# Performance work log

Measured on AMD Instinct MI355X. Metric: run time of the kernel, lower is better.

## Reference

```python
import math
import jax, jax.numpy as jnp
from jax import lax

D_MODEL = 1024
BATCH = 8
SEQ = 4096
DEPTH = 2

GRID_W = 64
CTX_LEN = 256
N_EVEN = (DEPTH + 1) // 2
N_ODD = DEPTH // 2
EPS = 1e-6

NA_HEADS = 8
NA_HEAD_DIM = 64
D_A = NA_HEADS * NA_HEAD_DIM
NA_WIN_H_MAX = 8
NA_WIN_W = 16
D_B = 512
CONV_WIDTH = 31
D_IN_AB = 3 * D_A + 2 * D_B
ML_HEADS = 8
ML_QK_DIM = 64
ML_V_DIM = 128
D_CQK = ML_HEADS * ML_QK_DIM
D_CV = ML_HEADS * ML_V_DIM
ML_SHORT_CONV = 5
ML_CHUNK = 128
D_IN_C = 2 * D_CQK + 2 * D_CV + 4 * ML_HEADS
ROPE_BASE = 10000.0
D_FF = ((math.ceil(8 * D_MODEL / 3) + 255) // 256) * 256


def rms_norm(x, g):
    xf = x.astype(jnp.float32)
    y = xf * lax.rsqrt(jnp.mean(xf * xf, axis=-1, keepdims=True) + EPS)
    return (y * g.astype(jnp.float32)).astype(x.dtype)


def layer_norm(x, g, b):
    xf = x.astype(jnp.float32)
    mu = jnp.mean(xf, axis=-1, keepdims=True)
    var = jnp.mean(jnp.square(xf - mu), axis=-1, keepdims=True)
    y = (xf - mu) * lax.rsqrt(var + EPS)
    return (y * g.astype(jnp.float32) + b.astype(jnp.float32)).astype(x.dtype)


def modulate(x, g, shift, scale):
    return rms_norm(x, g) * (1 + scale) + shift


def depthwise_conv(x, w, b):
    width = w.shape[0]
    pad = width // 2
    y = lax.conv_general_dilated(x, w[:, None, :].astype(x.dtype), window_strides=(1,),
                                 padding=[(pad, width - 1 - pad)],
                                 dimension_numbers=('NWC', 'WIO', 'NWC'),
                                 feature_group_count=x.shape[-1])
    return y + b


def rope_1d(xa, pos):
    nf = xa.shape[-1] // 2
    inv = ROPE_BASE ** (-jnp.arange(nf, dtype=jnp.float32) / nf)
    ang = pos.astype(jnp.float32)[:, None] * inv[None, :]
    cos = jnp.cos(ang)[None, :, None, :]
    sin = jnp.sin(ang)[None, :, None, :]
    x1 = xa[..., :nf].astype(jnp.float32)
    x2 = xa[..., nf:].astype(jnp.float32)
    return jnp.concatenate([x1 * cos - x2 * sin, x1 * sin + x2 * cos], axis=-1).astype(xa.dtype)


def axial_rope(x, row_pos, col_pos):
    half = x.shape[-1] // 2
    return jnp.concatenate([rope_1d(x[..., :half], row_pos), rope_1d(x[..., half:], col_pos)], axis=-1)


def swiglu(h, w_gate, w_up, w_down):
    return (jax.nn.silu(h @ w_gate) * (h @ w_up)) @ w_down


def neighbourhood_attention(q, k, v, k_ctx, v_ctx, rpb):
    B, T, H, dh = q.shape
    rows = T // GRID_W
    win_h = min(NA_WIN_H_MAX, rows)
    n_loc = win_h * NA_WIN_W
    qg = q.reshape(B, rows, GRID_W, H, dh)
    kg = k.reshape(B, rows, GRID_W, H, dh)
    vg = v.reshape(B, rows, GRID_W, H, dh)
    col = jnp.arange(GRID_W)
    c0 = jnp.clip(col - NA_WIN_W // 2, 0, GRID_W - NA_WIN_W)
    col_idx = c0[:, None] + jnp.arange(NA_WIN_W)[None, :]
    col_rel = col_idx - col[:, None] + (NA_WIN_W - 1)
    rpb_cols = rpb[:, :, col_rel]

    def row_block(r):
        r0 = jnp.clip(r - win_h // 2, 0, rows - win_h)
        q_r = lax.dynamic_index_in_dim(qg, r, axis=1, keepdims=False)
        k_rows = lax.dynamic_slice_in_dim(kg, r0, win_h, axis=1)
        v_rows = lax.dynamic_slice_in_dim(vg, r0, win_h, axis=1)
        k_win = k_rows[:, :, col_idx]
        v_win = v_rows[:, :, col_idx]
        s_loc = jnp.einsum('bchd,bacwhd->bhcaw', q_r, k_win).astype(jnp.float32)
        row_rel = r0 + jnp.arange(win_h) - r + (NA_WIN_H_MAX - 1)
        bias = jnp.take(rpb_cols, row_rel, axis=1).transpose(0, 2, 1, 3)
        s_loc = (s_loc + bias[None].astype(jnp.float32)).reshape(B, H, GRID_W, n_loc)
        s_ctx = jnp.einsum('bchd,bnhd->bhcn', q_r, k_ctx).astype(jnp.float32)
        p = jax.nn.softmax(jnp.concatenate([s_loc, s_ctx], axis=-1), axis=-1).astype(v.dtype)
        p_loc = p[..., :n_loc].reshape(B, H, GRID_W, win_h, NA_WIN_W)
        p_ctx = p[..., n_loc:]
        return (jnp.einsum('bhcaw,bacwhd->bchd', p_loc, v_win)
                + jnp.einsum('bhcn,bnhd->bchd', p_ctx, v_ctx))

    o = lax.map(row_block, jnp.arange(rows))
    return o.transpose(1, 0, 2, 3, 4).reshape(B, T, H * dh)


def na_conv_mixer(h_lat, h_ctx, w_in, q_g, k_g, rpb, conv_w, conv_b, ln_g, ln_b, w_out, ctx_out):
    def project(h):
        B, T, _ = h.shape
        q, k, v, u, gt = jnp.split(h @ w_in, [D_A, 2 * D_A, 3 * D_A, 3 * D_A + D_B], axis=-1)
        heads = lambda a: a.reshape(B, T, NA_HEADS, NA_HEAD_DIM)
        q = rms_norm(heads(q), q_g) * NA_HEAD_DIM ** -0.5
        k = rms_norm(heads(k), k_g)
        return q, k, heads(v), u * jax.nn.sigmoid(gt)

    def conv_module(glu):
        y = depthwise_conv(glu, conv_w, conv_b)
        return jax.nn.silu(layer_norm(y, ln_g, ln_b))

    qc, kc, vc, glu_c = project(h_ctx)
    ql, kl, vl, glu_l = project(h_lat)
    att_lat = neighbourhood_attention(ql, kl, vl, kc, vc, rpb)
    out_lat = jnp.concatenate([att_lat, conv_module(glu_l)], axis=-1) @ w_out
    out_ctx = None
    if ctx_out:
        B, N = qc.shape[:2]
        s = jnp.einsum('bnhd,bmhd->bhnm', qc, kc).astype(jnp.float32)
        p = jax.nn.softmax(s, axis=-1).astype(vc.dtype)
        att_c = jnp.einsum('bhnm,bmhd->bnhd', p, vc).reshape(B, N, D_A)
        out_ctx = jnp.concatenate([att_c, conv_module(glu_c)], axis=-1) @ w_out
    return out_lat, out_ctx


def mlstm_chunkwise(q, k, v, ig, lf, state, return_h):
    B, H, T, dk = q.shape
    L = min(ML_CHUNK, T)
    nc = T // L

    def chunks(a):
        a = a.astype(jnp.float32).reshape(a.shape[:2] + (nc, L) + a.shape[3:])
        return jnp.moveaxis(a, 2, 0)

    causal = jnp.tril(jnp.ones((L, L), dtype=bool))

    def step(carry, xs):
        S, n, m = carry
        qc, kc, vc, igc, lfc = xs
        b = jnp.cumsum(lfc, axis=-1)
        b_end = b[..., -1]
        w_end = b_end[..., None] - b + igc
        m_new = jnp.maximum(b_end + m, jnp.max(w_end, axis=-1))
        decay = jnp.exp(b_end + m - m_new)
        wk = jnp.exp(w_end - m_new[..., None])
        S_new = decay[..., None, None] * S + jnp.einsum('bhl,bhlk,bhlv->bhkv', wk, kc, vc)
        n_new = decay[..., None] * n + jnp.einsum('bhl,bhlk->bhk', wk, kc)
        if not return_h:
            return (S_new, n_new, m_new), None
        g = b + m[..., None]
        dmat = jnp.where(causal, b[..., :, None] - b[..., None, :] + igc[..., None, :], -jnp.inf)
        m_q = jnp.maximum(g, jnp.max(dmat, axis=-1))
        p = jnp.exp(dmat - m_q[..., None]) * jnp.einsum('bhik,bhjk->bhij', qc, kc)
        inter = jnp.exp(g - m_q)
        num = inter[..., None] * jnp.einsum('bhik,bhkv->bhiv', qc, S) + jnp.einsum('bhij,bhjv->bhiv', p, vc)
        den = inter * jnp.einsum('bhik,bhk->bhi', qc, n) + jnp.sum(p, axis=-1)
        h = num / jnp.maximum(jnp.abs(den), jnp.exp(-m_q))[..., None]
        return (S_new, n_new, m_new), h

    carry, h = lax.scan(step, state, (chunks(q), chunks(k), chunks(v), chunks(ig), chunks(lf)))
    if return_h:
        h = jnp.moveaxis(h, 0, 2).reshape(B, H, T, -1)
    return h, carry


def mlstm_mixer(h_lat, h_ctx, w_in, conv_w, conv_b, gate_b, norm_g, w_out, row_pos, col_pos, ctx_out):
    def project(h, use_rope):
        B, T, _ = h.shape
        qk, v, o, gates = jnp.split(h @ w_in, [2 * D_CQK, 2 * D_CQK + D_CV, 2 * D_CQK + 2 * D_CV], axis=-1)
        qk = jax.nn.silu(depthwise_conv(qk, conv_w, conv_b))
        q, k = jnp.split(qk, 2, axis=-1)
        q = q.reshape(B, T, ML_HEADS, ML_QK_DIM) * ML_QK_DIM ** -0.5
        k = k.reshape(B, T, ML_HEADS, ML_QK_DIM)
        if use_rope:
            q = axial_rope(q, row_pos, col_pos)
            k = axial_rope(k, row_pos, col_pos)
        v = v.reshape(B, T, ML_HEADS, ML_V_DIM)
        heads = lambda a: jnp.transpose(a, (0, 2, 1, 3))
        g = jnp.transpose(gates.astype(jnp.float32) + gate_b.astype(jnp.float32), (0, 2, 1))
        ig_f, ig_b, fg_f, fg_b = jnp.split(g, 4, axis=1)
        return (heads(q), heads(k), heads(v), o, ig_f, ig_b,
                jax.nn.log_sigmoid(fg_f), jax.nn.log_sigmoid(fg_b))

    rev = lambda a: jnp.flip(a, axis=2)
    qc, kc, vc, oc, igf_c, igb_c, lff_c, lfb_c = project(h_ctx, False)
    ql, kl, vl, ol, igf_l, igb_l, lff_l, lfb_l = project(h_lat, True)
    B, H = ql.shape[:2]
    zero = (jnp.zeros((B, H, ML_QK_DIM, ML_V_DIM), jnp.float32),
            jnp.zeros((B, H, ML_QK_DIM), jnp.float32),
            jnp.zeros((B, H), jnp.float32))
    hcf, st_f = mlstm_chunkwise(qc, kc, vc, igf_c, lff_c, zero, ctx_out)
    hcb, st_b = mlstm_chunkwise(rev(qc), rev(kc), rev(vc), rev(igb_c), rev(lfb_c), zero, ctx_out)
    hlf, _ = mlstm_chunkwise(ql, kl, vl, igf_l, lff_l, st_f, True)
    hlb, _ = mlstm_chunkwise(rev(ql), rev(kl), rev(vl), rev(igb_l), rev(lfb_l), st_b, True)

    def finish(h, o):
        Bh, Hh, T, dv = h.shape
        h = rms_norm(jnp.transpose(h, (0, 2, 1, 3)), norm_g.reshape(Hh, dv)).reshape(Bh, T, Hh * dv)
        return (h.astype(o.dtype) * jax.nn.sigmoid(o)) @ w_out

    out_lat = finish(hlf + rev(hlb), ol)
    out_ctx = finish(hcf + rev(hcb), oc) if ctx_out else None
    return out_lat, out_ctx


def setup_inputs(seed: int = 0) -> dict:
    key = jax.random.key(seed)
    ks = iter(jax.random.split(key, 40))
    nrm = lambda shape, s: jax.random.normal(next(ks), shape, jnp.float32) * s
    D = D_MODEL
    inp = {}
    inp['x'] = nrm((BATCH, SEQ, D), 1.0)
    inp['c'] = nrm((BATCH, D), 1.0)
    inp['ctx'] = nrm((BATCH, CTX_LEN, D), 1.0)
    inp['c_ctx'] = nrm((D,), 1.0)
    inp['ada_w'] = nrm((DEPTH, D, 6 * D), 0.5 * D ** -0.5)
    inp['ada_b'] = nrm((DEPTH, 6 * D), 0.02)
    inp['norm_mix_g'] = 1.0 + nrm((DEPTH, D), 0.02)
    inp['norm_ffn_g'] = 1.0 + nrm((DEPTH, D), 0.02)
    inp['ffn_w_gate'] = nrm((DEPTH, D, D_FF), D ** -0.5)
    inp['ffn_w_up'] = nrm((DEPTH, D, D_FF), D ** -0.5)
    inp['ffn_w_down'] = nrm((DEPTH, D_FF, D), D_FF ** -0.5)
    inp['ab_w_in'] = nrm((N_EVEN, D, D_IN_AB), D ** -0.5)
    inp['na_q_norm_g'] = 1.0 + nrm((N_EVEN, NA_HEAD_DIM), 0.02)
    inp['na_k_norm_g'] = 1.0 + nrm((N_EVEN, NA_HEAD_DIM), 0.02)
    inp['na_rpb'] = nrm((N_EVEN, NA_HEADS, 2 * NA_WIN_H_MAX - 1, 2 * NA_WIN_W - 1), 0.1)
    inp['conv_w'] = nrm((N_EVEN, CONV_WIDTH, D_B), CONV_WIDTH ** -0.5)
    inp['conv_b'] = nrm((N_EVEN, D_B), 0.02)
    inp['conv_ln_g'] = 1.0 + nrm((N_EVEN, D_B), 0.02)
    inp['conv_ln_b'] = nrm((N_EVEN, D_B), 0.02)
    inp['ab_w_out'] = nrm((N_EVEN, D_A + D_B, D), (D_A + D_B) ** -0.5)
    inp['ml_w_in'] = nrm((N_ODD, D, D_IN_C), D ** -0.5)
    inp['ml_conv_w'] = nrm((N_ODD, ML_SHORT_CONV, 2 * D_CQK), ML_SHORT_CONV ** -0.5)
    inp['ml_conv_b'] = nrm((N_ODD, 2 * D_CQK), 0.02)
# ... rest of the reference not shown
```

## Files before the change

kernel.hip:

```cpp
#include <hip/hip_runtime.h>
#include <hip/hip_cooperative_groups.h>
#include <cstdio>
#include <cstdint>
namespace cg = cooperative_groups;
#ifndef REPMASK
#define REPMASK 0
#endif

namespace pg8 {
#define PG8_LAS __attribute__((address_space(3)))
typedef unsigned short bf16_t;
typedef short bf16x8 __attribute__((ext_vector_type(8)));
typedef float f32x4 __attribute__((ext_vector_type(4)));
typedef unsigned u32x4 __attribute__((ext_vector_type(4)));
typedef unsigned u32x2 __attribute__((ext_vector_type(2)));
constexpr int BM = 256, BK = 64, HALF = 128, HTB = HALF * BK * 2  , STAGE_BYTES = 8 * HTB, NXCD = 8, WGM = 4;

__host__ __device__ __forceinline__ int lds_byte(int r, int c) { const int st = (r >> 4) * 2 + (c >> 5), rr = r & 15, cc = c & 31, ob = rr * 64 + cc * 2; return st * 1024 + (ob ^ (((ob >> 9) & 1) << 5)); }
__host__ __device__ __forceinline__ void stage_rc(int b, int& R, int& C) { const int st = b / 1024, sb = b % 1024, swz = sb ^ (((sb >> 9) & 1) << 5); R = (st >> 1) * 16 + swz / 64; C = (st & 1) * 32 + (swz % 64) / 2; }
__host__ __device__ __forceinline__ int perm32(int rho) { const int n = rho >> 4, i = rho & 15; return 8 * (i >> 2) + 4 * n + (i & 3); }

struct Unit { int pm, pn; };
struct Gemm { const bf16_t* A; const bf16_t* Bt; int M, N, K; };

struct StaticOrder {
    int nM, nN, nwg, G, c;
    __host__ __device__ void init(int M, int N, int G_, int c_) { nM = M / BM; nN = N / BM; nwg = nM * nN; G = G_; c = c_; }
    __host__ __device__ bool next(int i, Unit& u) const {
        const long L = (long)i * G + c; if (L >= nwg) return false;
        int wgid = (int)L; { const int q = nwg / NXCD, r = nwg % NXCD, xcd = wgid % NXCD, off = wgid / NXCD; wgid = (xcd < r ? xcd * (q + 1) : r * (q + 1) + (xcd - r) * q) + off; }
        const int nig = WGM * nN, gid = wgid / nig, fm = gid * WGM, gsz = (nM - fm) < WGM ? (nM - fm) : WGM;
        u.pm = fm + ((wgid % nig) % gsz); u.pn = (wgid % nig) / gsz; return true;
    }
    __device__ __forceinline__ void a_ready(const Unit&) const {}
    __device__ __forceinline__ void done(const Unit&) const {}
};


struct OneUnit { int pm, pn, valid;
    __device__ __forceinline__ bool next(int i, Unit& u) const { if (i != 0 || !valid) return false; u.pm = pm; u.pn = pn; return true; }
    __device__ __forceinline__ void a_ready(const Unit&) const {}
    __device__ __forceinline__ void done(const Unit&) const {} };
struct XcdPanels { int x, j, nb, P, PL, pm0, pmx, nN;
    __device__ __forceinline__ bool next(int i, Unit& u) const {
        const int t = i * nb + j; if (j < 0 || t >= P * nN) return false;
        int grp = t / (2 * nN), r = t - grp * 2 * nN; const int gsz = (P - 2 * grp) >= 2 ? 2 : 1;
        const int idx = 2 * grp + (gsz == 2 ? (r & 1) : 0); u.pn = gsz == 2 ? (r >> 1) : r;
        u.pm = idx < PL ? pm0 + x * PL + idx : pmx + x; return true; }
    __device__ __forceinline__ void a_ready(const Unit&) const {}
    __device__ __forceinline__ void done(const Unit&) const {} };

__device__ __forceinline__ unsigned cvt_pk_bf16(float lo, float hi) { unsigned r; asm volatile("v_cvt_pk_bf16_f32 %0, %1, %2" : "=v"(r) : "v"(lo), "v"(hi)); return r; }
__device__ __forceinline__ u32x4 pack8(const f32x4 v0, const f32x4 v1) { u32x4 w; w.x = cvt_pk_bf16(v0[0], v0[1]); w.y = cvt_pk_bf16(v0[2], v0[3]); w.z = cvt_pk_bf16(v1[0], v1[1]); w.w = cvt_pk_bf16(v1[2], v1[3]); return w; }
__device__ __forceinline__ float fast_sigmoid(float x) { return __builtin_amdgcn_rcpf(1.0f + __expf(-x)); }

struct EpiStore {
    static constexpr bool PERM = true, AFTER_DRAIN = false;
    bf16_t* O; int ldc;
    __device__ __forceinline__ void operator()(const f32x4 (&acc)[2][2][4][2], const Unit& u, int wr, int wc, int fr, int fq) const {
        const int row0 = u.pm * BM + wr * 64 + fr, col0 = u.pn * BM + wc * 32 + 8 * fq;
#pragma unroll
        for (int ai = 0; ai < 2; ++ai)
#pragma unroll
            for (int m = 0; m < 4; ++m) { bf16_t* rowp = O + (size_t)(row0 + ai * HALF + m * 16) * ldc + col0;
#pragma unroll
                for (int bj = 0; bj < 2; ++bj) *(u32x4*)(rowp + bj * HALF) = pack8(acc[ai][bj][m][0], acc[ai][bj][m][1]); }
    }
};
struct EpiResid {
    static constexpr bool PERM = true, AFTER_DRAIN = false;
    const bf16_t* res_lat; const bf16_t* res_ctx; float* out; const float* gate;
    __device__ __forceinline__ void operator()(const f32x4 (&acc)[2][2][4][2], const Unit& u, int wr, int wc, int fr, int fq) const {
        const int base = u.pm * BM; const int bb = base < 32768 ? (base >> 12) : 8; const bf16_t* res = base < 32768 ? res_lat : res_ctx;
        const int row0 = base + wr * 64 + fr, col0 = u.pn * BM + wc * 32 + 8 * fq;
        f32x4 gv[2][2];
#pragma unroll
        for (int bj = 0; bj < 2; ++bj)
#pragma unroll
            for (int n = 0; n < 2; ++n) gv[bj][n] = *(const f32x4*)(gate + (size_t)bb * 6144 + col0 + bj * HALF + 4 * n);
#pragma unroll
        for (int ai = 0; ai < 2; ++ai)
#pragma unroll
            for (int m = 0; m < 4; ++m) { const size_t ro = (size_t)(row0 + ai * HALF + m * 16) * 1024 + col0;
#pragma unroll
                for (int bj = 0; bj < 2; ++bj)
#pragma unroll
                    for (int n = 0; n < 2; ++n) { const size_t ix = ro + bj * HALF + 4 * n; const u32x2 rw = *(const u32x2*)(res + ix);
                        const f32x4 r = {__builtin_bit_cast(float, rw.x << 16), __builtin_bit_cast(float, rw.x & 0xffff0000u), __builtin_bit_cast(float, rw.y << 16), __builtin_bit_cast(float, rw.y & 0xffff0000u)};
                        *(f32x4*)(out + ix) = r + gv[bj][n] * acc[ai][bj][m][n]; } }
    }
};
struct EpiSwiGLU {
    static constexpr bool PERM = true, AFTER_DRAIN = false;
    bf16_t* O; int ldc;
    __device__ __forceinline__ void operator()(const f32x4 (&acc)[2][2][4][2], const Unit& u, int wr, int wc, int fr, int fq) const {
        const int row0 = u.pm * BM + wr * 64 + fr, col0 = u.pn * HALF + wc * 32 + 8 * fq;
#pragma unroll
        for (int ai = 0; ai < 2; ++ai)
#pragma unroll
            for (int m = 0; m < 4; ++m) {
                f32x4 o[2];
#pragma unroll
                for (int n = 0; n < 2; ++n)
#pragma unroll
                    for (int e = 0; e < 4; ++e) { const float g = acc[ai][0][m][n][e], up = acc[ai][1][m][n][e]; o[n][e] = g * fast_sigmoid(g) * up; }
                *(u32x4*)(O + (size_t)(row0 + ai * HALF + m * 16) * ldc + col0) = pack8(o[0], o[1]);
            }
    }
};
struct EpiMlIn {
    static constexpr bool PERM = true, AFTER_DRAIN = false;
    bf16_t* O; float* gates; const float* gate_b;
    __device__ __forceinline__ void operator()(const f32x4 (&acc)[2][2][4][2], const Unit& u, int wr, int wc, int fr, int fq) const {
        const int row0 = u.pm * BM + wr * 64 + fr;
        if (u.pn < 12) {
            const int col0 = u.pn * BM + wc * 32 + 8 * fq;
#pragma unroll
            for (int ai = 0; ai < 2; ++ai)
#pragma unroll
                for (int m = 0; m < 4; ++m) { bf16_t* rowp = O + (size_t)(row0 + ai * HALF + m * 16) * 3072 + col0;
#pragma unroll
                    for (int bj = 0; bj < 2; ++bj) *(u32x4*)(rowp + bj * HALF) = pack8(acc[ai][bj][m][0], acc[ai][bj][m][1]); }
        } else if (wc == 0) {
            const int col0 = 8 * fq;
#pragma unroll
            for (int ai = 0; ai < 2; ++ai)
#pragma unroll
                for (int m = 0; m < 4; ++m)
#pragma unroll
                    for (int n = 0; n < 2; ++n) { f32x4 v = acc[ai][0][m][n] + *(const f32x4*)(gate_b + col0 + 4 * n);
                        if (col0 >= 16) {
#pragma unroll
                            for (int e = 0; e < 4; ++e) { const float x = v[e]; v[e] = fminf(x, 0.f) - log1pf(__expf(-fabsf(x))); } }
                        *(f32x4*)(gates + (size_t)(row0 + ai * HALF + m * 16) * 32 + col0 + 4 * n) = v; }
        }
    }
};


template <bool RES_BF16> struct EpiResid2 {
    static constexpr bool PERM = true, AFTER_DRAIN = false;
    const void* res_lat; const void* res_ctx; bf16_t* out; const float* gate; const float* gm; bf16_t* A2; float* rss;
    __device__ __forceinline__ void operator()(const f32x4 (&acc)[2][2][4][2], const Unit& u, int wr, int wc, int fr, int fq) const {
        const int base = u.pm * BM; const int bb = base < 32768 ? (base >> 12) : 8; const void* res = base < 32768 ? res_lat : res_ctx;
        const int row0 = base + wr * 64 + fr, col0 = u.pn * BM + wc * 32 + 8 * fq;
        f32x4 gv[2][2], gmv[2][2];
#pragma unroll
        for (int bj = 0; bj < 2; ++bj)
#pragma unroll
            for (int n = 0; n < 2; ++n) { gv[bj][n] = *(const f32x4*)(gate + (size_t)bb * 6144 + col0 + bj * HALF + 4 * n); gmv[bj][n] = *(const f32x4*)(gm + (size_t)bb * 1024 + col0 + bj * HALF + 4 * n); }
#pragma unroll
        for (int ai = 0; ai < 2; ++ai)
#pragma unroll
            for (int m = 0; m < 4; ++m) { const int row = row0 + ai * HALF + m * 16; const size_t ro = (size_t)row * 1024 + col0; float ss = 0.f;
#pragma unroll
                for (int bj = 0; bj < 2; ++bj) { f32x4 r[2];
                    if constexpr (RES_BF16) { const u32x4 rw = *(const u32x4*)((const bf16_t*)res + ro + bj * HALF);
                        r[0] = (f32x4){__builtin_bit_cast(float, rw.x << 16), __builtin_bit_cast(float, rw.x & 0xffff0000u), __builtin_bit_cast(float, rw.y << 16), __builtin_bit_cast(float, rw.y & 0xffff0000u)};
                        r[1] = (f32x4){__builtin_bit_cast(float, rw.z << 16), __builtin_bit_cast(float, rw.z & 0xffff0000u), __builtin_bit_cast(float, rw.w << 16), __builtin_bit_cast(float, rw.w & 0xffff0000u)}; }
                    else { r[0] = *(const f32x4*)((const float*)res + ro + bj * HALF); r[1] = *(const f32x4*)((const float*)res + ro + bj * HALF + 4); }
                    f32x4 o[2];
#pragma unroll
                    for (int n = 0; n < 2; ++n) { o[n] = r[n] + gv[bj][n] * acc[ai][bj][m][n]; ss += (o[n][0] * o[n][0] + o[n][1] * o[n][1]) + (o[n][2] * o[n][2] + o[n][3] * o[n][3]); }
                    *(u32x4*)(out + ro + bj * HALF) = pack8(o[0], o[1]);
                    *(u32x4*)(A2 + ro + bj * HALF) = pack8(o[0] * gmv[bj][0], o[1] * gmv[bj][1]); }
                ss += __shfl_xor(ss, 16); ss += __shfl_xor(ss, 32);
                if (fq == 0) (void)__hip_atomic_fetch_add(rss + row, ss, __ATOMIC_RELAXED, __HIP_MEMORY_SCOPE_AGENT); }
    }
};
struct EpiSwiGLU2 {
    static constexpr bool PERM = true, AFTER_DRAIN = false;
    bf16_t* O; int ldc; const float* rss; const float* shw; int ldn;
    __device__ __forceinline__ void operator()(const f32x4 (&acc)[2][2][4][2], const Unit& u, int wr, int wc, int fr, int fq) const {
        const int base = u.pm * BM; const int bb = base < 32768 ? (base >> 12) : 8;
        const int row0 = base + wr * 64 + fr, col0 = u.pn * HALF + wc * 32 + 8 * fq, bcol0 = u.pn * BM + wc * 32 + 8 * fq;
        f32x4 sg[2], su[2];
#pragma unroll
        for (int n = 0; n < 2; ++n) { sg[n] = *(const f32x4*)(shw + (size_t)bb * ldn + bcol0 + 4 * n); su[n] = *(const f32x4*)(shw + (size_t)bb * ldn + bcol0 + HALF + 4 * n); }
#pragma unroll
        for (int ai = 0; ai < 2; ++ai)
#pragma unroll
            for (int m = 0; m < 4; ++m) { const int row = row0 + ai * HALF + m * 16; const float rstd = rsqrtf(rss[row] * (1.f / 1024.f) + 1e-6f);
                f32x4 o[2];
#pragma unroll
                for (int n = 0; n < 2; ++n)
#pragma unroll
                    for (int e = 0; e < 4; ++e) { const float g = acc[ai][0][m][n][e] * rstd + sg[n][e], up = acc[ai][1][m][n][e] * rstd + su[n][e]; o[n][e] = g * fast_sigmoid(g) * up; }
                *(u32x4*)(O + (size_t)row * ldc + col0) = pack8(o[0], o[1]);
            }
    }
};
struct EpiMlIn2 {
    static constexpr bool PERM = true, AFTER_DRAIN = false;
    bf16_t* O; float* gates; const float* gate_b; const float* rss; const float* shw;
    __device__ __forceinline__ void operator()(const f32x4 (&acc)[2][2][4][2], const Unit& u, int wr, int wc, int fr, int fq) const {
        const int base = u.pm * BM; const int bb = base < 32768 ? (base >> 12) : 8;
        const int row0 = base + wr * 64 + fr;
        if (u.pn < 12) {
            const int col0 = u.pn * BM + wc * 32 + 8 * fq;
            f32x4 sv[2][2];
#pragma unroll
            for (int bj = 0; bj < 2; ++bj)
#pragma unroll
                for (int n = 0; n < 2; ++n) sv[bj][n] = *(const f32x4*)(shw + (size_t)bb * 3328 + col0 + bj * HALF + 4 * n);
#pragma unroll
            for (int ai = 0; ai < 2; ++ai)
#pragma unroll
                for (int m = 0; m < 4; ++m) { const int row = row0 + ai * HALF + m * 16; const float rstd = rsqrtf(rss[row] * (1.f / 1024.f) + 1e-6f); bf16_t* rowp = O + (size_t)row * 3072 + col0;
#pragma unroll
                    for (int bj = 0; bj < 2; ++bj) *(u32x4*)(rowp + bj * HALF) = pack8(acc[ai][bj][m][0] * rstd + sv[bj][0], acc[ai][bj][m][1] * rstd + sv[bj][1]); }
        } else if (wc == 0) {
            const int col0 = 8 * fq;
#pragma unroll
            for (int ai = 0; ai < 2; ++ai)
#pragma unroll
                for (int m = 0; m < 4; ++m) { const int row = row0 + ai * HALF + m * 16; const float rstd = rsqrtf(rss[row] * (1.f / 1024.f) + 1e-6f);
#pragma unroll
// ... 200 lines not shown
        const int drow0 = kind == 0 ? n0 : ((n0 >> 7) * 256 + (kind == 2 ? 128 : 0) + (n0 & 127));
        const int c = lane & 7;
#pragma unroll
        for (int j = 0; j < 4; ++j) { const int n = (lane >> 3) + 8 * j; const LAS float* s = scr + (8 * c) * 33 + n;
            u32x4 o; o.x = pk2(s[0 * 33], s[1 * 33]); o.y = pk2(s[2 * 33], s[3 * 33]); o.z = pk2(s[4 * 33], s[5 * 33]); o.w = pk2(s[6 * 33], s[7 * 33]);
            *(u32x4*)(WT + (size_t)(drow0 + n) * K + k0 + 8 * c) = o; }
        asm volatile("s_waitcnt lgkmcnt(0)" ::: "memory");
    }
    start = (start + items) % NGW;
}

__device__ __forceinline__ void phase_prologue(const Params& p, LAS unsigned char* lds, int tid, int lane, int wave) {
    unsigned char* ws = p.ws;
    const int gw = blockIdx.x * NWAVES + wave, NGW = gridDim.x * NWAVES;
    LAS float* scr = (LAS float*)(lds + wave * 8704);
    int start = 0;
    transpose_matrix(p.in[11], D, NAB, (bf16*)(ws + WS_W_ABIN), 0, scr, gw, NGW, lane, start);
    __syncthreads();
    LAS float* sv = (LAS float*)lds;
    LAS float* part = (LAS float*)(lds + 40960);
    for (int i = tid; i < 9 * 1024; i += NTHR) { const float c = i < 8192 ? p.in[1][i] : p.in[3][i - 8192]; sv[i] = silu_f(c); }
    __syncthreads();
    float* mod = (float*)(ws + WS_MOD);
    for (int item = blockIdx.x; item < 192; item += gridDim.x) {
        const int l = item / 96, cgp = item % 96, col = cgp * 64 + lane;
        const float* W = p.in[4] + (size_t)l * D * 6144 + col;
        float a[9];
#pragma unroll
        for (int b = 0; b < 9; ++b) a[b] = 0.f;
#pragma unroll 16
        for (int k = wave * 128; k < wave * 128 + 128; ++k) { const float wv = W[(size_t)k * 6144];
#pragma unroll
            for (int b = 0; b < 9; ++b) a[b] += sv[b * 1024 + k] * wv; }
#pragma unroll
        for (int b = 0; b < 9; ++b) part[(wave * 9 + b) * 64 + lane] = a[b];
        __syncthreads();
        for (int i = tid; i < 576; i += NTHR) { const int b = i >> 6, ln = i & 63; float s = 0.f;
#pragma unroll
            for (int w = 0; w < 8; ++w) s += part[(w * 9 + b) * 64 + ln];
            mod[(size_t)(l * 9 + b) * 6144 + cgp * 64 + ln] = s + p.in[5][l * 6144 + cgp * 64 + ln]; }
        __syncthreads();
    }
}


__device__ __forceinline__ void phase_aux(const Params& p, LAS unsigned char* lds, int tid, int lane, int wave) {
    unsigned char* ws = p.ws; const float* mod = (const float*)(ws + WS_MOD);
    const int gt = blockIdx.x * NTHR + tid, NGT = gridDim.x * NTHR;
    const int gw = blockIdx.x * NWAVES + wave, NGW = gridDim.x * NWAVES;
    float* rss = (float*)(ws + WS_RSS); for (int i = gt; i < 3 * MT; i += NGT) rss[i] = 0.f;
    float* gm = (float*)(ws + WS_GM);
    for (int i = gt; i < 3 * 9 * 1024; i += NGT) { const int s = i / 9216, r = i % 9216, bb = r >> 10, k = r & 1023;
        const float* ng = s == 1 ? p.in[6] + D : (s == 0 ? p.in[7] : p.in[7] + D); const int l = s == 0 ? 0 : 1; const int sc_off = s == 1 ? 1024 : 4096;
        gm[i] = ng[k] * (1.0f + mod[(size_t)(l * 9 + bb) * 6144 + sc_off + k]); }
    __syncthreads();
}
__device__ __forceinline__ void shw_compute(const Params& p, int s, int rank, int nblk, LAS unsigned char* lds, int tid, int lane, int wave) {
    unsigned char* ws = p.ws; const float* mod = (const float*)(ws + WS_MOD);
    const int gw = rank * NWAVES + wave, NGW = nblk * NWAVES;
    LAS float* shl = (LAS float*)lds;
    float* shw = (float*)(ws + WS_SHW);
    const int l = s == 0 ? 0 : 1, sh_off = s == 1 ? 0 : 3072, N = s == 1 ? NMLP : 2 * DFF;
    const bf16* Wt = (const bf16*)(ws + (s == 0 ? WS_W_GU0 : (s == 1 ? WS_W_MLIN : WS_W_GU1)));
    float* dst = shw + (s == 0 ? 0 : (s == 1 ? 9 * 5632 : 9 * 5632 + 9 * 3328));
    __syncthreads();
    for (int i = tid; i < 9 * 1024; i += NTHR) shl[i] = mod[(size_t)(l * 9 + (i >> 10)) * 6144 + sh_off + (i & 1023)];
    __syncthreads();
    for (int n = gw; n < N; n += NGW) {
        float w[16]; { const u32x4* wp = (const u32x4*)(Wt + (size_t)n * D + lane * 16); float t8[8]; unpack8(wp[0], t8);
#pragma unroll
            for (int e = 0; e < 8; ++e) w[e] = t8[e];
            unpack8(wp[1], t8);
#pragma unroll
            for (int e = 0; e < 8; ++e) w[8 + e] = t8[e]; }
        float res = 0.f;
#pragma unroll
        for (int bb = 0; bb < 9; ++bb) { float a = 0.f; const LAS f32x4* sp = (const LAS f32x4*)(shl + bb * 1024 + lane * 16);
#pragma unroll
            for (int j = 0; j < 4; ++j) { const f32x4 sv = sp[j]; a += (w[4 * j] * sv[0] + w[4 * j + 1] * sv[1]) + (w[4 * j + 2] * sv[2] + w[4 * j + 3] * sv[3]); }
            a = wave_sum(a); if (lane == bb) res = a; }
        if (lane < 9) dst[(size_t)lane * N + n] = res;
    }
    __syncthreads();
}
__device__ __forceinline__ void side_weights(const Params& p, int set, int rank, int nblk, LAS unsigned char* lds, int tid, int lane, int wave) {
    unsigned char* ws = p.ws;
    const int gw = rank * NWAVES + wave, NGW = nblk * NWAVES;
    LAS float* scr = (LAS float*)(lds + wave * 8704);
    int start = 0;
    if (set == 0) {
        transpose_matrix(p.in[19], D, D, (bf16*)(ws + WS_W_ABOUT), 0, scr, gw, NGW, lane, start);
        transpose_matrix(p.in[8], D, DFF, (bf16*)(ws + WS_W_GU0), 1, scr, gw, NGW, lane, start);
        transpose_matrix(p.in[9], D, DFF, (bf16*)(ws + WS_W_GU0), 2, scr, gw, NGW, lane, start);
    } else if (set == 1) {
        transpose_matrix(p.in[10], DFF, D, (bf16*)(ws + WS_W_DN0), 0, scr, gw, NGW, lane, start);
        transpose_matrix(p.in[20], D, NML, (bf16*)(ws + WS_W_MLIN), 0, scr, gw, NGW, lane, start);
        u32x4* z = (u32x4*)(ws + WS_W_MLIN + (size_t)NML * D * 2); const int n16 = (NMLP - NML) * D * 2 / 16;
        for (int i = rank * NTHR + tid; i < n16; i += nblk * NTHR) z[i] = (u32x4){0u, 0u, 0u, 0u};
    } else {
        transpose_matrix(p.in[25], D, D, (bf16*)(ws + WS_W_MLOUT), 0, scr, gw, NGW, lane, start);
        transpose_matrix(p.in[8] + (size_t)D * DFF, D, DFF, (bf16*)(ws + WS_W_GU1), 1, scr, gw, NGW, lane, start);
        transpose_matrix(p.in[9] + (size_t)D * DFF, D, DFF, (bf16*)(ws + WS_W_GU1), 2, scr, gw, NGW, lane, start);
        transpose_matrix(p.in[10] + (size_t)DFF * D, DFF, D, (bf16*)(ws + WS_W_DN1), 0, scr, gw, NGW, lane, start);
    }
    __syncthreads();
}

// ... 502 lines not shown
    if (threadIdx.x == 0) (void)xb_add(&bar[XB_XCNT(b.x)], 1u);
    return b;
}
__device__ __forceinline__ void xcd_barrier_complete(unsigned* bar, unsigned x, unsigned& nloc, unsigned& nx) {
    const unsigned G = gridDim.x * gridDim.y * gridDim.z;
    unsigned sum, cnt, mine, sp = 0u;
    for (;;) {
        sum = 0u; cnt = 0u; mine = 0u;
#pragma unroll
        for (unsigned j = 0; j < 16; ++j) { const unsigned c = xb_ld(&bar[XB_XCNT(j)]); sum += c; cnt += (c > 0u) ? 1u : 0u; mine = (j == x) ? c : mine; }
        if (sum == G) break;
        __builtin_amdgcn_s_sleep(1);
        if ((++sp & 255u) == 0u) { if (xb_ld(&bar[XB_TMO])) break; if (sp > XB_SPIN_CAP) { atomicAdd(&bar[XB_TMO], 1u); break; } }
    }
    nloc = mine > 0u ? mine : 1u; nx = cnt > 0u ? cnt : 1u;
}

__device__ __forceinline__ void xcd_barrier(const XcdBarrier& b) {
    asm volatile("s_waitcnt vmcnt(0)" ::: "memory");
    __syncthreads();
    if (threadIdx.x == 0) {
        unsigned* bar = b.bar;
        __builtin_amdgcn_s_waitcnt(0);
        unsigned nloc = b.st[0], nx = b.st[1];
        if (nloc == 0u) { xcd_barrier_complete(bar, b.x, nloc, nx); b.st[0] = nloc; b.st[1] = nx; }
        const unsigned old = xb_add(&bar[XB_XSUB(b.x)], 1u);
        const unsigned gen = old / nloc;
        if (old + 1u == (gen + 1u) * nloc) {
            __builtin_amdgcn_fence(__ATOMIC_RELEASE, "agent");
            asm volatile("s_waitcnt vmcnt(0)" ::: "memory");
            const unsigned og = xb_add(&bar[XB_TOP], 1u);
            const unsigned tg = og / nx;
            if (og + 1u == (tg + 1u) * nx) xb_add(&bar[XB_TOPGEN], 1u);
            else XB_SPIN(xb_ld(&bar[XB_TOPGEN]) == tg, bar);
            __builtin_amdgcn_fence(__ATOMIC_ACQUIRE, "agent");
            xb_add(&bar[XB_XGEN(b.x)], 1u);
            asm volatile("s_waitcnt vmcnt(0)" ::: "memory");
        } else {
            XB_SPIN(xb_ld(&bar[XB_XGEN(b.x)]) == gen, bar);
            __builtin_amdgcn_fence(__ATOMIC_ACQUIRE, "agent");
            asm volatile("s_waitcnt vmcnt(0)" ::: "memory");
        }
    }
    __syncthreads();
}

__global__ void __launch_bounds__(NTHR) fwd_megakernel(Params p) {
    extern __shared__ __attribute__((aligned(16))) unsigned char lds_raw[];
    LAS unsigned char* lds = (LAS unsigned char*)lds_raw;
    cg::grid_group grid = cg::this_grid();
    const int tid = threadIdx.x, lane = tid & 63, wave = __builtin_amdgcn_readfirstlane(tid >> 6);
    unsigned char* ws = p.ws;
    float* mod = (float*)(ws + WS_MOD);
    bf16* BUFA = (bf16*)(ws + WS_BUFA); bf16* XS = (bf16*)(ws + WS_XS); bf16* QKV = (bf16*)(ws + WS_QKV);
    float* GATES = (float*)(ws + WS_GATES); bf16* CTXQK = (bf16*)(ws + WS_CTXQK); float* NPREV = (float*)(ws + WS_NPREV); float* MPREV = (float*)(ws + WS_MPREV);
    bf16* QKP = (bf16*)p.out;
    bf16* SPREV = (bf16*)((unsigned char*)p.out + 64 * MiB);
    const float* x_in = p.in[0]; const float* ctx_in = p.in[2] - (size_t)MLAT * D;
    const int lo = p.ph_lo, hi = p.ph_hi;
    if (tid < 4) ((LAS unsigned*)(lds + LDS_XB_OFF))[tid] = 0u;
    __syncthreads();
    const XcdBarrier xbar = xcd_barrier_post((unsigned*)(ws + WS_BAR), (volatile LAS unsigned*)(lds + LDS_XB_OFF));
    const int G = gridDim.x, bx = blockIdx.x;
#define RUN(k) (lo <= (k) && (k) < hi)
#define NREP(k) ((((REPMASK) >> (k)) & 1) ? 2 : 1)
#define SIDE(units) const int ex_ = (units) % G; const bool idle_ = ex_ == 0 || bx >= ex_; const int rank_ = ex_ == 0 ? bx : bx - ex_, nblk_ = ex_ == 0 ? G : G - ex_;
#define SYNC(k) do { if (RUN(k) && (k) + 1 < hi) { if (hi > 1000) grid.sync(); else xcd_barrier(xbar); } } while (0)

    if (RUN(0)) for (int rp = 0; rp < NREP(0); ++rp) phase_prologue(p, lds, tid, lane, wave);
    SYNC(0);
    float* RSS = (float*)(ws + WS_RSS); const float* SHW = (const float*)(ws + WS_SHW); const float* GM = (const float*)(ws + WS_GM);
    bf16* AOUT = (bf16*)p.out;
    if (RUN(1)) { phase_aux(p, lds, tid, lane, wave); phase_norm(x_in, ctx_in, p.in[6], mod, 0, 1024, MT, BUFA, lane, wave); }
    SYNC(1);
    if (RUN(2)) { pg8::Gemm g{BUFA, (const bf16*)(ws + WS_W_ABIN), MT, NAB, D}; pg8::StaticOrder S; S.init(MT, NAB, G, bx); pg8::EpiStore E{QKV, LDQ0};
        pg8::gemm_phase<pg8::EpiStore, pg8::StaticOrder, true, true>(lds, g, S, E);
        SIDE((MT / 256) * (NAB / 256)); if (idle_) side_weights(p, 0, rank_, nblk_, lds, tid, lane, wave); }
    SYNC(2);
    if (RUN(4)) { shw_compute(p, 0, bx, G, lds, tid, lane, wave);
        for (int rp = 0; rp < NREP(20); ++rp) phase_conv(QKV, p.in[15], p.in[16], p.in[17], p.in[18], BUFA, lds, tid, lane, wave);
        for (int rp = 0; rp < NREP(4); ++rp) phase_attn(QKV, p.in[14], p.in[12], p.in[13], BUFA, lds, lane, wave); }
    SYNC(4);
    if (RUN(5)) { pg8::Gemm g{BUFA, (const bf16*)(ws + WS_W_ABOUT), MT, D, D}; pg8::StaticOrder S; S.init(MT, D, G, bx); pg8::EpiResid2<false> E{x_in, ctx_in, XS, mod + 2048, GM, AOUT, RSS};
        pg8::gemm_phase<pg8::EpiResid2<false>, pg8::StaticOrder, true, true>(lds, g, S, E);
        SIDE((MT / 256) * (D / 256)); if (idle_) { side_weights(p, 1, rank_, nblk_, lds, tid, lane, wave); side_weights(p, 2, rank_, nblk_, lds, tid, lane, wave); } }
    SYNC(5);
    if (RUN(7)) { pg8::Gemm g{AOUT, (const bf16*)(ws + WS_W_GU0), MT, 2 * DFF, D}; pg8::StaticOrder S; S.init(MT, 2 * DFF, G, bx); pg8::EpiSwiGLU2 E{QKV, DFF, RSS, SHW, 2 * DFF};
        pg8::gemm_phase<pg8::EpiSwiGLU2, pg8::StaticOrder, true, true>(lds, g, S, E);
        SIDE((MT / 256) * (2 * DFF / 256)); if (idle_) shw_compute(p, 1, rank_, nblk_, lds, tid, lane, wave); }
    SYNC(7);
    const float* mod1 = mod + 9 * 6144;
    if (G == 256) {
        if (RUN(8)) { pg8::Gemm g{QKV, (const bf16*)(ws + WS_W_DN0), MT, D, DFF}; pg8::StaticOrder S; S.init(MLAT, D, G, bx); pg8::EpiResid2<true> E{XS, XS, XS, mod + 5120, GM + 9216, BUFA, RSS + MT};
            pg8::gemm_phase<pg8::EpiResid2<true>, pg8::StaticOrder, true, true>(lds, g, S, E); }
        SYNC(8);
        if (RUN(9)) {
            if (bx < 32) { pg8::Gemm g{QKV, (const bf16*)(ws + WS_W_DN0), MT, D, DFF}; pg8::OneUnit S{128 + (bx >> 2), bx & 3, 1}; pg8::EpiResid2<true> E{XS, XS, XS, mod + 5120, GM + 9216, BUFA, RSS + MT};
                pg8::gemm_phase<pg8::EpiResid2<true>, pg8::OneUnit, true, true>(lds, g, S, E); }
            else { pg8::Gemm g{BUFA, (const bf16*)(ws + WS_W_MLIN), MT, NMLP, D}; pg8::XcdPanels S{(bx - 32) & 7, (bx - 32) >> 3, 28, 8, 8, 0, 0, NMLP / 256};
                pg8::EpiMlIn2 E{QKV, GATES, p.in[23], RSS + MT, SHW + 9 * 5632};
                pg8::gemm_phase<pg8::EpiMlIn2, pg8::XcdPanels, true, true>(lds, g, S, E); }
        }
        SYNC(9);
        if (RUN(10)) { pg8::Gemm g{BUFA, (const bf16*)(ws + WS_W_MLIN), MT, NMLP, D}; pg8::XcdPanels S{bx & 7, bx >> 3, 32, 9, 8, 64, 128, NMLP / 256};
            pg8::EpiMlIn2 E{QKV, GATES, p.in[23], RSS + MT, SHW + 9 * 5632};
            pg8::gemm_phase<pg8::EpiMlIn2, pg8::XcdPanels, true, true>(lds, g, S, E); }
        SYNC(10);
    } else {
    if (RUN(8)) { pg8::Gemm g{QKV, (const bf16*)(ws + WS_W_DN0), MT, D, DFF}; pg8::StaticOrder S; S.init(MT, D, G, bx); pg8::EpiResid2<true> E{XS, XS, XS, mod + 5120, GM + 9216, BUFA, RSS + MT};
        pg8::gemm_phase<pg8::EpiResid2<true>, pg8::StaticOrder, true, true>(lds, g, S, E); }
    SYNC(8);
    if (RUN(10)) { pg8::Gemm g{BUFA, (const bf16*)(ws + WS_W_MLIN), MT, NMLP, D}; pg8::StaticOrder S; S.init(MT, NMLP, G, bx); pg8::EpiMlIn2 E{QKV, GATES, p.in[23], RSS + MT, SHW + 9 * 5632};
        pg8::gemm_phase<pg8::EpiMlIn2, pg8::StaticOrder, true, true>(lds, g, S, E); }
    SYNC(10);
    }
    if (RUN(11)) shw_compute(p, 2, bx, G, lds, tid, lane, wave);
    if (RUN(11)) for (int rp = 0; rp < NREP(11); ++rp) phase_mlprep(QKV, p.in[21], p.in[22], QKP, CTXQK, lane, wave);
    SYNC(11);
    if (RUN(12)) for (int rp = 0; rp < NREP(12); ++rp) phase_mlscan(QKV, QKP, CTXQK, GATES, SPREV, NPREV, MPREV, lds, tid, lane, wave);
    SYNC(12);
    if (RUN(13)) for (int rp = 0; rp < NREP(13); ++rp) phase_mlout(QKV, QKP, GATES, SPREV, NPREV, MPREV, p.in[24], BUFA, lds, tid, lane, wave);
    SYNC(13);
    if (RUN(14)) { pg8::Gemm g{BUFA, (const bf16*)(ws + WS_W_MLOUT), MLAT, D, D}; pg8::StaticOrder S; S.init(MLAT, D, G, bx); pg8::EpiResid2<true> E{XS, XS, XS, mod1 + 2048, GM + 2 * 9216, AOUT, RSS + 2 * MT};
        pg8::gemm_phase<pg8::EpiResid2<true>, pg8::StaticOrder, true, true>(lds, g, S, E); }
    SYNC(14);
    if (RUN(16)) { pg8::Gemm g{AOUT, (const bf16*)(ws + WS_W_GU1), MLAT, 2 * DFF, D}; pg8::StaticOrder S; S.init(MLAT, 2 * DFF, G, bx); pg8::EpiSwiGLU2 E{QKV, DFF, RSS + 2 * MT, SHW + 9 * 5632 + 9 * 3328, 2 * DFF};
        pg8::gemm_phase<pg8::EpiSwiGLU2, pg8::StaticOrder, true, true>(lds, g, S, E); }
    SYNC(16);
    if (RUN(17)) { pg8::Gemm g{QKV, (const bf16*)(ws + WS_W_DN1), MLAT, D, DFF}; pg8::StaticOrder S; S.init(MLAT, D, G, bx); pg8::EpiResid E{XS, XS, p.out, mod1 + 5120};
        pg8::gemm_phase<pg8::EpiResid, pg8::StaticOrder, true, true>(lds, g, S, E); }
#undef RUN
#undef SYNC
}

extern "C" void kernel_launch(void* const* d_in, const int* in_sizes, int n_in, void* d_out, int out_size, void* d_ws, size_t ws_size, hipStream_t stream) {
    static int grid = 0;
    if (grid == 0) {
        if (n_in != 26 || out_size != MLAT * D || ws_size < WS_END) { fprintf(stderr, "kernel_launch: unexpected shapes (n_in %d out %d ws %zu)\n", n_in, out_size, ws_size); grid = -1; return; }
        int dev = 0, cus = 0, per_cu = 0;
        hipGetDevice(&dev); hipDeviceGetAttribute(&cus, hipDeviceAttributeMultiprocessorCount, dev);
        hipFuncSetAttribute((const void*)fwd_megakernel, hipFuncAttributeMaxDynamicSharedMemorySize, LDS_BYTES);
        hipOccupancyMaxActiveBlocksPerMultiprocessor(&per_cu, (const void*)fwd_megakernel, NTHR, LDS_BYTES);
        if (per_cu < 1) { fprintf(stderr, "kernel_launch: occupancy query says %d blocks per CU\n", per_cu); per_cu = 1; }
        (void)hipGetLastError();
        grid = cus * per_cu;
    }
    if (grid < 0) return;
    if (hipMemsetAsync((char*)d_ws + WS_BAR, 0, WS_BAR_BYTES, stream) != hipSuccess) { fprintf(stderr, "kernel_launch: memset of barrier words failed\n"); return; }
    Params p{};
    for (int i = 0; i < 26; ++i) p.in[i] = (const float*)d_in[i];
    p.out = (float*)d_out; p.ws = (unsigned char*)d_ws; p.ph_lo = 0; p.ph_hi = 18; p.rep = REPMASK;
    void* args[] = {&p};
    hipError_t e = hipLaunchCooperativeKernel((const void*)fwd_megakernel, dim3(grid), dim3(NTHR), args, LDS_BYTES, stream);
    if (e != hipSuccess) fprintf(stderr, "cooperative launch failed: %s (grid %d)\n", hipGetErrorString(e), grid);
}
```

Before: 2.211 ms.

## Drop separate residual-stream store by rebuilding residual from modulated output

```diff
diff --git a/kernel.hip b/kernel.hip
--- a/kernel.hip
+++ b/kernel.hip
@@ -69,15 +69,15 @@
 };
 struct EpiResid {
     static constexpr bool PERM = true, AFTER_DRAIN = false;
-    const bf16_t* res_lat; const bf16_t* res_ctx; float* out; const float* gate;
+    const bf16_t* res_lat; const bf16_t* res_ctx; const float* rgm; float* out; const float* gate;
     __device__ __forceinline__ void operator()(const f32x4 (&acc)[2][2][4][2], const Unit& u, int wr, int wc, int fr, int fq) const {
         const int base = u.pm * BM; const int bb = base < 32768 ? (base >> 12) : 8; const bf16_t* res = base < 32768 ? res_lat : res_ctx;
         const int row0 = base + wr * 64 + fr, col0 = u.pn * BM + wc * 32 + 8 * fq;
-        f32x4 gv[2][2];
+        f32x4 gv[2][2], rgv[2][2];
 #pragma unroll
         for (int bj = 0; bj < 2; ++bj)
 #pragma unroll
-            for (int n = 0; n < 2; ++n) gv[bj][n] = *(const f32x4*)(gate + (size_t)bb * 6144 + col0 + bj * HALF + 4 * n);
+            for (int n = 0; n < 2; ++n) { gv[bj][n] = *(const f32x4*)(gate + (size_t)bb * 6144 + col0 + bj * HALF + 4 * n); rgv[bj][n] = *(const f32x4*)(rgm + (size_t)bb * 1024 + col0 + bj * HALF + 4 * n); }
 #pragma unroll
         for (int ai = 0; ai < 2; ++ai)
 #pragma unroll
@@ -87,7 +87,7 @@
 #pragma unroll
                     for (int n = 0; n < 2; ++n) { const size_t ix = ro + bj * HALF + 4 * n; const u32x2 rw = *(const u32x2*)(res + ix);
                         const f32x4 r = {__builtin_bit_cast(float, rw.x << 16), __builtin_bit_cast(float, rw.x & 0xffff0000u), __builtin_bit_cast(float, rw.y << 16), __builtin_bit_cast(float, rw.y & 0xffff0000u)};
-                        *(f32x4*)(out + ix) = r + gv[bj][n] * acc[ai][bj][m][n]; } }
+                        *(f32x4*)(out + ix) = r * rgv[bj][n] + gv[bj][n] * acc[ai][bj][m][n]; } }
     }
 };
 struct EpiSwiGLU {
@@ -138,31 +138,31 @@
 };
 
 
-template <bool RES_BF16> struct EpiResid2 {
+template <bool RES_SCALED> struct EpiResid2 {
     static constexpr bool PERM = true, AFTER_DRAIN = false;
-    const void* res_lat; const void* res_ctx; bf16_t* out; const float* gate; const float* gm; bf16_t* A2; float* rss;
+    const void* res_lat; const void* res_ctx; const float* rgm; const float* gate; const float* gm; bf16_t* A2; float* rss;
     __device__ __forceinline__ void operator()(const f32x4 (&acc)[2][2][4][2], const Unit& u, int wr, int wc, int fr, int fq) const {
         const int base = u.pm * BM; const int bb = base < 32768 ? (base >> 12) : 8; const void* res = base < 32768 ? res_lat : res_ctx;
         const int row0 = base + wr * 64 + fr, col0 = u.pn * BM + wc * 32 + 8 * fq;
-        f32x4 gv[2][2], gmv[2][2];
+        f32x4 gv[2][2], gmv[2][2], rgv[2][2];
 #pragma unroll
         for (int bj = 0; bj < 2; ++bj)
 #pragma unroll
-            for (int n = 0; n < 2; ++n) { gv[bj][n] = *(const f32x4*)(gate + (size_t)bb * 6144 + col0 + bj * HALF + 4 * n); gmv[bj][n] = *(const f32x4*)(gm + (size_t)bb * 1024 + col0 + bj * HALF + 4 * n); }
+            for (int n = 0; n < 2; ++n) { gv[bj][n] = *(const f32x4*)(gate + (size_t)bb * 6144 + col0 + bj * HALF + 4 * n); gmv[bj][n] = *(const f32x4*)(gm + (size_t)bb * 1024 + col0 + bj * HALF + 4 * n);
+                if constexpr (RES_SCALED) rgv[bj][n] = *(const f32x4*)(rgm + (size_t)bb * 1024 + col0 + bj * HALF + 4 * n); else rgv[bj][n] = (f32x4){1.f, 1.f, 1.f, 1.f}; }
 #pragma unroll
         for (int ai = 0; ai < 2; ++ai)
 #pragma unroll
             for (int m = 0; m < 4; ++m) { const int row = row0 + ai * HALF + m * 16; const size_t ro = (size_t)row * 1024 + col0; float ss = 0.f;
 #pragma unroll
                 for (int bj = 0; bj < 2; ++bj) { f32x4 r[2];
-                    if constexpr (RES_BF16) { const u32x4 rw = *(const u32x4*)((const bf16_t*)res + ro + bj * HALF);
-                        r[0] = (f32x4){__builtin_bit_cast(float, rw.x << 16), __builtin_bit_cast(float, rw.x & 0xffff0000u), __builtin_bit_cast(float, rw.y << 16), __builtin_bit_cast(float, rw.y & 0xffff0000u)};
-                        r[1] = (f32x4){__builtin_bit_cast(float, rw.z << 16), __builtin_bit_cast(float, rw.z & 0xffff0000u), __builtin_bit_cast(float, rw.w << 16), __builtin_bit_cast(float, rw.w & 0xffff0000u)}; }
+                    if constexpr (RES_SCALED) { const u32x4 rw = *(const u32x4*)((const bf16_t*)res + ro + bj * HALF);
+                        r[0] = (f32x4){__builtin_bit_cast(float, rw.x << 16), __builtin_bit_cast(float, rw.x & 0xffff0000u), __builtin_bit_cast(float, rw.y << 16), __builtin_bit_cast(float, rw.y & 0xffff0000u)} * rgv[bj][0];
+                        r[1] = (f32x4){__builtin_bit_cast(float, rw.z << 16), __builtin_bit_cast(float, rw.z & 0xffff0000u), __builtin_bit_cast(float, rw.w << 16), __builtin_bit_cast(float, rw.w & 0xffff0000u)} * rgv[bj][1]; }
                     else { r[0] = *(const f32x4*)((const float*)res + ro + bj * HALF); r[1] = *(const f32x4*)((const float*)res + ro + bj * HALF + 4); }
                     f32x4 o[2];
 #pragma unroll
                     for (int n = 0; n < 2; ++n) { o[n] = r[n] + gv[bj][n] * acc[ai][bj][m][n]; ss += (o[n][0] * o[n][0] + o[n][1] * o[n][1]) + (o[n][2] * o[n][2] + o[n][3] * o[n][3]); }
-                    *(u32x4*)(out + ro + bj * HALF) = pack8(o[0], o[1]);
                     *(u32x4*)(A2 + ro + bj * HALF) = pack8(o[0] * gmv[bj][0], o[1] * gmv[bj][1]); }
                 ss += __shfl_xor(ss, 16); ss += __shfl_xor(ss, 32);
                 if (fq == 0) (void)__hip_atomic_fetch_add(rss + row, ss, __ATOMIC_RELAXED, __HIP_MEMORY_SCOPE_AGENT); }
@@ -469,7 +469,7 @@
     float* gm = (float*)(ws + WS_GM);
     for (int i = gt; i < 3 * 9 * 1024; i += NGT) { const int s = i / 9216, r = i % 9216, bb = r >> 10, k = r & 1023;
         const float* ng = s == 1 ? p.in[6] + D : (s == 0 ? p.in[7] : p.in[7] + D); const int l = s == 0 ? 0 : 1; const int sc_off = s == 1 ? 1024 : 4096;
-        gm[i] = ng[k] * (1.0f + mod[(size_t)(l * 9 + bb) * 6144 + sc_off + k]); }
+        const float gmv_ = ng[k] * (1.0f + mod[(size_t)(l * 9 + bb) * 6144 + sc_off + k]); gm[i] = gmv_; gm[3 * 9216 + i] = fabsf(gmv_) > 1e-30f ? 1.0f / gmv_ : 0.f; }
     __syncthreads();
 }
 __device__ __forceinline__ void shw_compute(const Params& p, int s, int rank, int nblk, LAS unsigned char* lds, int tid, int lane, int wave) {
@@ -1078,7 +1078,7 @@
     const int tid = threadIdx.x, lane = tid & 63, wave = __builtin_amdgcn_readfirstlane(tid >> 6);
     unsigned char* ws = p.ws;
     float* mod = (float*)(ws + WS_MOD);
-    bf16* BUFA = (bf16*)(ws + WS_BUFA); bf16* XS = (bf16*)(ws + WS_XS); bf16* QKV = (bf16*)(ws + WS_QKV);
+    bf16* BUFA = (bf16*)(ws + WS_BUFA); bf16* XSA = (bf16*)(ws + WS_XS); bf16* XSB = (bf16*)(ws + WS_XS + 68 * MiB);     bf16* QKV = (bf16*)(ws + WS_QKV);
     float* GATES = (float*)(ws + WS_GATES); bf16* CTXQK = (bf16*)(ws + WS_CTXQK); float* NPREV = (float*)(ws + WS_NPREV); float* MPREV = (float*)(ws + WS_MPREV);
     bf16* QKP = (bf16*)p.out;
     bf16* SPREV = (bf16*)((unsigned char*)p.out + 64 * MiB);
@@ -1095,7 +1095,7 @@
 
     if (RUN(0)) for (int rp = 0; rp < NREP(0); ++rp) phase_prologue(p, lds, tid, lane, wave);
     SYNC(0);
-    float* RSS = (float*)(ws + WS_RSS); const float* SHW = (const float*)(ws + WS_SHW); const float* GM = (const float*)(ws + WS_GM);
+    float* RSS = (float*)(ws + WS_RSS); const float* SHW = (const float*)(ws + WS_SHW); const float* GM = (const float*)(ws + WS_GM); const float* GMI = GM + 3 * 9216;
     bf16* AOUT = (bf16*)p.out;
     if (RUN(1)) { phase_aux(p, lds, tid, lane, wave); phase_norm(x_in, ctx_in, p.in[6], mod, 0, 1024, MT, BUFA, lane, wave); }
     SYNC(1);
@@ -1107,7 +1107,7 @@
         for (int rp = 0; rp < NREP(20); ++rp) phase_conv(QKV, p.in[15], p.in[16], p.in[17], p.in[18], BUFA, lds, tid, lane, wave);
         for (int rp = 0; rp < NREP(4); ++rp) phase_attn(QKV, p.in[14], p.in[12], p.in[13], BUFA, lds, lane, wave); }
     SYNC(4);
-    if (RUN(5)) { pg8::Gemm g{BUFA, (const bf16*)(ws + WS_W_ABOUT), MT, D, D}; pg8::StaticOrder S; S.init(MT, D, G, bx); pg8::EpiResid2<false> E{x_in, ctx_in, XS, mod + 2048, GM, AOUT, RSS};
+    if (RUN(5)) { pg8::Gemm g{BUFA, (const bf16*)(ws + WS_W_ABOUT), MT, D, D}; pg8::StaticOrder S; S.init(MT, D, G, bx); pg8::EpiResid2<false> E{x_in, ctx_in, nullptr, mod + 2048, GM, AOUT, RSS};
         pg8::gemm_phase<pg8::EpiResid2<false>, pg8::StaticOrder, true, true>(lds, g, S, E);
         SIDE((MT / 256) * (D / 256)); if (idle_) { side_weights(p, 1, rank_, nblk_, lds, tid, lane, wave); side_weights(p, 2, rank_, nblk_, lds, tid, lane, wave); } }
     SYNC(5);
@@ -1117,26 +1117,26 @@
     SYNC(7);
     const float* mod1 = mod + 9 * 6144;
     if (G == 256) {
-        if (RUN(8)) { pg8::Gemm g{QKV, (const bf16*)(ws + WS_W_DN0), MT, D, DFF}; pg8::StaticOrder S; S.init(MLAT, D, G, bx); pg8::EpiResid2<true> E{XS, XS, XS, mod + 5120, GM + 9216, BUFA, RSS + MT};
+        if (RUN(8)) { pg8::Gemm g{QKV, (const bf16*)(ws + WS_W_DN0), MT, D, DFF}; pg8::StaticOrder S; S.init(MLAT, D, G, bx); pg8::EpiResid2<true> E{AOUT, AOUT, GMI, mod + 5120, GM + 9216, XSB, RSS + MT};
             pg8::gemm_phase<pg8::EpiResid2<true>, pg8::StaticOrder, true, true>(lds, g, S, E); }
         SYNC(8);
         if (RUN(9)) {
-            if (bx < 32) { pg8::Gemm g{QKV, (const bf16*)(ws + WS_W_DN0), MT, D, DFF}; pg8::OneUnit S{128 + (bx >> 2), bx & 3, 1}; pg8::EpiResid2<true> E{XS, XS, XS, mod + 5120, GM + 9216, BUFA, RSS + MT};
+            if (bx < 32) { pg8::Gemm g{QKV, (const bf16*)(ws + WS_W_DN0), MT, D, DFF}; pg8::OneUnit S{128 + (bx >> 2), bx & 3, 1}; pg8::EpiResid2<true> E{AOUT, AOUT, GMI, mod + 5120, GM + 9216, XSB, RSS + MT};
                 pg8::gemm_phase<pg8::EpiResid2<true>, pg8::OneUnit, true, true>(lds, g, S, E); }
-            else { pg8::Gemm g{BUFA, (const bf16*)(ws + WS_W_MLIN), MT, NMLP, D}; pg8::XcdPanels S{(bx - 32) & 7, (bx - 32) >> 3, 28, 8, 8, 0, 0, NMLP / 256};
+            else { pg8::Gemm g{XSB, (const bf16*)(ws + WS_W_MLIN), MT, NMLP, D}; pg8::XcdPanels S{(bx - 32) & 7, (bx - 32) >> 3, 28, 8, 8, 0, 0, NMLP / 256};
                 pg8::EpiMlIn2 E{QKV, GATES, p.in[23], RSS + MT, SHW + 9 * 5632};
                 pg8::gemm_phase<pg8::EpiMlIn2, pg8::XcdPanels, true, true>(lds, g, S, E); }
         }
         SYNC(9);
-        if (RUN(10)) { pg8::Gemm g{BUFA, (const bf16*)(ws + WS_W_MLIN), MT, NMLP, D}; pg8::XcdPanels S{bx & 7, bx >> 3, 32, 9, 8, 64, 128, NMLP / 256};
+        if (RUN(10)) { pg8::Gemm g{XSB, (const bf16*)(ws + WS_W_MLIN), MT, NMLP, D}; pg8::XcdPanels S{bx & 7, bx >> 3, 32, 9, 8, 64, 128, NMLP / 256};
             pg8::EpiMlIn2 E{QKV, GATES, p.in[23], RSS + MT, SHW + 9 * 5632};
             pg8::gemm_phase<pg8::EpiMlIn2, pg8::XcdPanels, true, true>(lds, g, S, E); }
         SYNC(10);
     } else {
-    if (RUN(8)) { pg8::Gemm g{QKV, (const bf16*)(ws + WS_W_DN0), MT, D, DFF}; pg8::StaticOrder S; S.init(MT, D, G, bx); pg8::EpiResid2<true> E{XS, XS, XS, mod + 5120, GM + 9216, BUFA, RSS + MT};
+    if (RUN(8)) { pg8::Gemm g{QKV, (const bf16*)(ws + WS_W_DN0), MT, D, DFF}; pg8::StaticOrder S; S.init(MT, D, G, bx); pg8::EpiResid2<true> E{AOUT, AOUT, GMI, mod + 5120, GM + 9216, XSB, RSS + MT};
         pg8::gemm_phase<pg8::EpiResid2<true>, pg8::StaticOrder, true, true>(lds, g, S, E); }
     SYNC(8);
-    if (RUN(10)) { pg8::Gemm g{BUFA, (const bf16*)(ws + WS_W_MLIN), MT, NMLP, D}; pg8::StaticOrder S; S.init(MT, NMLP, G, bx); pg8::EpiMlIn2 E{QKV, GATES, p.in[23], RSS + MT, SHW + 9 * 5632};
+    if (RUN(10)) { pg8::Gemm g{XSB, (const bf16*)(ws + WS_W_MLIN), MT, NMLP, D}; pg8::StaticOrder S; S.init(MT, NMLP, G, bx); pg8::EpiMlIn2 E{QKV, GATES, p.in[23], RSS + MT, SHW + 9 * 5632};
         pg8::gemm_phase<pg8::EpiMlIn2, pg8::StaticOrder, true, true>(lds, g, S, E); }
     SYNC(10);
     }
@@ -1147,13 +1147,13 @@
     SYNC(12);
     if (RUN(13)) for (int rp = 0; rp < NREP(13); ++rp) phase_mlout(QKV, QKP, GATES, SPREV, NPREV, MPREV, p.in[24], BUFA, lds, tid, lane, wave);
     SYNC(13);
-    if (RUN(14)) { pg8::Gemm g{BUFA, (const bf16*)(ws + WS_W_MLOUT), MLAT, D, D}; pg8::StaticOrder S; S.init(MLAT, D, G, bx); pg8::EpiResid2<true> E{XS, XS, XS, mod1 + 2048, GM + 2 * 9216, AOUT, RSS + 2 * MT};
+    if (RUN(14)) { pg8::Gemm g{BUFA, (const bf16*)(ws + WS_W_MLOUT), MLAT, D, D}; pg8::StaticOrder S; S.init(MLAT, D, G, bx); pg8::EpiResid2<true> E{XSB, XSB, GMI + 9216, mod1 + 2048, GM + 2 * 9216, XSA, RSS + 2 * MT};
         pg8::gemm_phase<pg8::EpiResid2<true>, pg8::StaticOrder, true, true>(lds, g, S, E); }
     SYNC(14);
-    if (RUN(16)) { pg8::Gemm g{AOUT, (const bf16*)(ws + WS_W_GU1), MLAT, 2 * DFF, D}; pg8::StaticOrder S; S.init(MLAT, 2 * DFF, G, bx); pg8::EpiSwiGLU2 E{QKV, DFF, RSS + 2 * MT, SHW + 9 * 5632 + 9 * 3328, 2 * DFF};
+    if (RUN(16)) { pg8::Gemm g{XSA, (const bf16*)(ws + WS_W_GU1), MLAT, 2 * DFF, D}; pg8::StaticOrder S; S.init(MLAT, 2 * DFF, G, bx); pg8::EpiSwiGLU2 E{QKV, DFF, RSS + 2 * MT, SHW + 9 * 5632 + 9 * 3328, 2 * DFF};
         pg8::gemm_phase<pg8::EpiSwiGLU2, pg8::StaticOrder, true, true>(lds, g, S, E); }
     SYNC(16);
-    if (RUN(17)) { pg8::Gemm g{QKV, (const bf16*)(ws + WS_W_DN1), MLAT, D, DFF}; pg8::StaticOrder S; S.init(MLAT, D, G, bx); pg8::EpiResid E{XS, XS, p.out, mod1 + 5120};
+    if (RUN(17)) { pg8::Gemm g{QKV, (const bf16*)(ws + WS_W_DN1), MLAT, D, DFF}; pg8::StaticOrder S; S.init(MLAT, D, G, bx); pg8::EpiResid E{XSA, XSA, GMI + 2 * 9216, p.out, mod1 + 5120};
         pg8::gemm_phase<pg8::EpiResid, pg8::StaticOrder, true, true>(lds, g, S, E); }
 #undef RUN
 #undef SYNC
```

After: 2.139 ms. -3.3%, faster.
